# Optimization experiments

Hardware: AMD Instinct MI355X
Metric: run time of the kernel (lower is better)

The kernel has to match this reference:

```python
import math
import jax, jax.numpy as jnp
from jax import lax

D_MODEL = 2048
BATCH = 4
SEQ = 2048
DEPTH = 4

GRID_W = 64
CTX_LEN = 256
N_MIXERS = 4
DEEPNORM_ALPHA = (2 * DEPTH) ** 0.25
DEEPNORM_BETA = (8 * DEPTH) ** -0.25
LN_EPS = 1e-5
ADA_CHUNKS = 6
D_FF = 4 * D_MODEL
BLOCK = 128
ROPE_BASE = 10000.0
NEG_INF = -1e30

LRU_WIDTH = D_MODEL
LRU_BLOCK_W = 256
LRU_BLOCKS = LRU_WIDTH // LRU_BLOCK_W
LRU_CONV_W = 4
LRU_C = 8.0

DIF_HEADS = 16
DIF_DH = 64
DIF_DV = 2 * DIF_DH

RET_HEADS = 8
RET_DK = D_MODEL // RET_HEADS
RET_DV = 2 * RET_DK
RET_CHUNK = 128

SWA_HEADS = 32
SWA_KV_HEADS = 8
SWA_GROUP = SWA_HEADS // SWA_KV_HEADS
SWA_DH = 64
WINDOW = 128

F32 = jnp.float32


def layer_norm(x, g, b):
    xf = x.astype(F32)
    mu = jnp.mean(xf, -1, keepdims=True)
    var = jnp.mean(jnp.square(xf - mu), -1, keepdims=True)
    y = (xf - mu) * lax.rsqrt(var + LN_EPS)
    return (y * g.astype(F32) + b.astype(F32)).astype(x.dtype)


def rms_norm(x, g=None):
    xf = x.astype(F32)
    y = xf * lax.rsqrt(jnp.mean(jnp.square(xf), -1, keepdims=True) + LN_EPS)
    if g is not None:
        y = y * g.astype(F32)
    return y.astype(x.dtype)


def axial_rope_tables(rows, head_dim):
    row = jnp.repeat(jnp.arange(rows, dtype=F32), GRID_W)
    col = jnp.tile(jnp.arange(GRID_W, dtype=F32), rows)
    half = head_dim // 2
    inv_freq = ROPE_BASE ** (-jnp.arange(0, half, 2, dtype=F32) / half)
    ang_r = row[:, None] * inv_freq[None, :]
    ang_c = col[:, None] * inv_freq[None, :]
    ang = jnp.concatenate([ang_r, ang_r, ang_c, ang_c], -1)
    return jnp.cos(ang), jnp.sin(ang)


def apply_rope(x, cos, sin):
    shape = (1, cos.shape[0]) + (1,) * (x.ndim - 3) + (cos.shape[1],)
    x1, x2, x3, x4 = jnp.split(x, 4, axis=-1)
    rot = jnp.concatenate([-x2, x1, -x4, x3], -1)
    return (x * cos.reshape(shape) + rot * sin.reshape(shape)).astype(x.dtype)


def squared_relu_mlp(u, w1, w2):
    return jnp.square(jax.nn.relu(u @ w1)) @ w2


def depthwise_conv_centred(x, w, b):
    k = w.shape[0]
    left = k // 2
    right = k - 1 - left
    y = lax.conv_general_dilated(x, w[:, None, :], (1,), [(left, right)],
                                 dimension_numbers=('NWC', 'WIO', 'NWC'),
                                 feature_group_count=x.shape[-1])
    return y + b


def block_diag(x, w):
    nb, bw, _ = w.shape
    xb = x.reshape(x.shape[:-1] + (nb, bw))
    return jnp.einsum('bsnc,ncd->bsnd', xb, w).reshape(x.shape)


def rglru_coeffs(xc, w_gate, b_gate, lam):
    r = jax.nn.sigmoid((block_diag(xc, w_gate[0]) + b_gate[0]).astype(F32))
    i = jax.nn.sigmoid((block_diag(xc, w_gate[1]) + b_gate[1]).astype(F32))
    log_a = -LRU_C * r * jax.nn.softplus(-lam.astype(F32))
    a = jnp.exp(log_a)
    b = jnp.sqrt(-jnp.expm1(2.0 * log_a)) * (i * xc.astype(F32))
    return a, b


def linear_scan(a, b, h0=None):
    def combine(left, right):
        return left[0] * right[0], right[0] * left[1] + right[1]
    a_cum, h = lax.associative_scan(combine, (a, b), axis=1)
    if h0 is not None:
        h = h + a_cum * h0[:, None, :]
    return h


def rglru_direction(x_c, x_l, w_gate, b_gate, lam, reverse):
    fl = (lambda t: jnp.flip(t, 1)) if reverse else (lambda t: t)
    a_c, b_c = rglru_coeffs(fl(x_c), w_gate, b_gate, lam)
    h_c = linear_scan(a_c, b_c)
    a_l, b_l = rglru_coeffs(fl(x_l), w_gate, b_gate, lam)
    h_l = linear_scan(a_l, b_l, h_c[:, -1])
    return fl(h_c), fl(h_l)


def rglru_mixer(u_lat, u_ctx, w_in, conv_w, conv_b, gate_w, gate_b, lam, w_out, ctx_out):
    def branches(u):
        gate_br, rec_br = jnp.split(u @ w_in, 2, -1)
        return jax.nn.gelu(gate_br), depthwise_conv_centred(rec_br, conv_w, conv_b)
    gate_c, x_c = branches(u_ctx)
    gate_l, x_l = branches(u_lat)
    hc_f, hl_f = rglru_direction(x_c, x_l, gate_w[0], gate_b[0], lam[0], False)
    hc_b, hl_b = rglru_direction(x_c, x_l, gate_w[1], gate_b[1], lam[1], True)
    y_lat = (gate_l * (hl_f + hl_b).astype(gate_l.dtype)) @ w_out
    if not ctx_out:
        return y_lat, None
    y_ctx = (gate_c * (hc_f + hc_b).astype(gate_c.dtype)) @ w_out
    return y_lat, y_ctx


def diff_attention_mixer(u_lat, u_ctx, w_qkv, lam, subln, w_out, cos, sin, layer_idx, ctx_out):
    B, S, _ = u_lat.shape
    scale = DIF_DH ** -0.5
    lam_init = 0.8 - 0.6 * math.exp(-0.3 * layer_idx)
    lam_full = (jnp.exp(jnp.sum(lam[0] * lam[1]).astype(F32))
                - jnp.exp(jnp.sum(lam[2] * lam[3]).astype(F32)) + lam_init)

    def proj(u):
        q, k, v = jnp.split(u @ w_qkv, 3, -1)
        n = u.shape[:2]
        return (q.reshape(n + (DIF_HEADS, 2, DIF_DH)), k.reshape(n + (DIF_HEADS, 2, DIF_DH)),
                v.reshape(n + (DIF_HEADS, DIF_DV)))

    q_l, k_l, v_l = proj(u_lat)
    q_c, k_c, v_c = proj(u_ctx)
    q_l = apply_rope(q_l, cos, sin)
    k_l = apply_rope(k_l, cos, sin)
    k_all = jnp.concatenate([k_l, k_c], 1)
    v_all = jnp.concatenate([v_l, v_c], 1)

    def attend(q, k, v):
        s = jnp.einsum('bqhmd,bkhmd->bhmqk', q, k).astype(F32) * scale
        p = jax.nn.softmax(s, -1)
        attn = p[:, :, 0] - lam_full * p[:, :, 1]
        return jnp.einsum('bhqk,bkhe->bqhe', attn.astype(v.dtype), v)

    def finish(o):
        o = rms_norm(o, subln) * (1.0 - lam_init)
        return o.reshape(o.shape[:2] + (DIF_HEADS * DIF_DV,)) @ w_out

    nb = S // BLOCK
    q_blocks = jnp.moveaxis(q_l.reshape(B, nb, BLOCK, DIF_HEADS, 2, DIF_DH), 1, 0)
    o = lax.map(lambda qb: attend(qb, k_all, v_all), q_blocks)
    y_lat = finish(jnp.moveaxis(o, 0, 1).reshape(B, S, DIF_HEADS, DIF_DV))
    if not ctx_out:
        return y_lat, None
    y_ctx = finish(attend(q_c, k_c, v_c))
    return y_lat, y_ctx


def retention_log_decays():
    log_gf = jnp.log1p(-jnp.exp2(-5.0 - jnp.arange(RET_HEADS, dtype=F32)))
    return log_gf, log_gf[::-1]


def retention_intra(q, k, v, log_gf, log_gb):
    C = q.shape[2]
    idx = jnp.arange(C)
    rel = (idx[:, None] - idx[None, :]).astype(F32)
    lg = jnp.where(rel[None] >= 0, log_gf[:, None, None], log_gb[:, None, None])
    decay = jnp.exp(jnp.abs(rel)[None] * lg)
    s = jnp.einsum('bnihd,bnjhd->bnhij', q, k) * decay
    return jnp.einsum('bnhij,bnjhe->bnihe', s, v)


def retention_inter(q, k, v, log_g, state0=None):
    B, N, C, H, dk = q.shape
    dv = v.shape[-1]
    pos = jnp.arange(C, dtype=F32)[:, None]
    q_dec = jnp.exp((pos + 1.0) * log_g)
    k_dec = jnp.exp((C - 1.0 - pos) * log_g)
    c_dec = jnp.exp(C * log_g)[:, None, None]
    if state0 is None:
        state0 = jnp.zeros((B, H, dk, dv), F32)

    def step(R, xs):
        qc, kc, vc = xs
        out = jnp.einsum('bihd,bhde->bihe', qc * q_dec[:, :, None], R)
        R = c_dec * R + jnp.einsum('bjhd,bjhe->bhde', kc * k_dec[:, :, None], vc)
        return R, out

    R, out = lax.scan(step, state0, (jnp.moveaxis(q, 1, 0), jnp.moveaxis(k, 1, 0), jnp.moveaxis(v, 1, 0)))
    return jnp.moveaxis(out, 0, 1), R


def retention_mixer(u_lat, u_ctx, w_qkvg, w_out, ctx_out):
    log_gf, log_gb = retention_log_decays()

    def proj(u):
        q, k, v, g = jnp.split(u @ w_qkvg, [D_MODEL, 2 * D_MODEL, 2 * D_MODEL + RET_HEADS * RET_DV], -1)
        n = u.shape[:2]
        q = q.reshape(n + (RET_HEADS, RET_DK)).astype(F32) * (RET_DK ** -0.5)
        k = k.reshape(n + (RET_HEADS, RET_DK)).astype(F32)
        v = v.reshape(n + (RET_HEADS, RET_DV)).astype(F32)
        return q, k, v, g

    def chunks(t):
        return t.reshape((t.shape[0], t.shape[1] // RET_CHUNK, RET_CHUNK) + t.shape[2:])

    def unchunk(t):
        return t.reshape((t.shape[0], t.shape[1] * t.shape[2]) + t.shape[3:])

    def rev(t):
        return jnp.flip(t, 1)

    def finish(q, k, v, g, inter_f, inter_b):
        B, S = q.shape[:2]
        o = unchunk(retention_intra(chunks(q), chunks(k), chunks(v), log_gf, log_gb) + inter_f) + rev(unchunk(inter_b))
        o = rms_norm(o).reshape(B, S, RET_HEADS * RET_DV)
        return (jax.nn.silu(g) * o.astype(g.dtype)) @ w_out

    q_c, k_c, v_c, g_c = proj(u_ctx)
    q_l, k_l, v_l, g_l = proj(u_lat)
    inter_cf, s_f = retention_inter(chunks(q_c), chunks(k_c), chunks(v_c), log_gf)
    inter_cb, s_b = retention_inter(chunks(rev(q_c)), chunks(rev(k_c)), chunks(rev(v_c)), log_gb)
    inter_lf, _ = retention_inter(chunks(q_l), chunks(k_l), chunks(v_l), log_gf, s_f)
    inter_lb, _ = retention_inter(chunks(rev(q_l)), chunks(rev(k_l)), chunks(rev(v_l)), log_gb, s_b)
    y_lat = finish(q_l, k_l, v_l, g_l, inter_lf, inter_lb)
    if not ctx_out:
        return y_lat, None
    y_ctx = finish(q_c, k_c, v_c, g_c, inter_cf, inter_cb)
    return y_lat, y_ctx


def window_gqa_mixer(u_lat, u_ctx, w_qkv, sink, w_out, cos, sin, ctx_out):
    B, S, _ = u_lat.shape
    L = u_ctx.shape[1]
    scale = SWA_DH ** -0.5

    def proj(u):
        q, k, v = jnp.split(u @ w_qkv, [SWA_HEADS * SWA_DH, (SWA_HEADS + SWA_KV_HEADS) * SWA_DH], -1)
        n = u.shape[:2]
        return (q.reshape(n + (SWA_KV_HEADS, SWA_GROUP, SWA_DH)), k.reshape(n + (SWA_KV_HEADS, SWA_DH)),
                v.reshape(n + (SWA_KV_HEADS, SWA_DH)))

    q_l, k_l, v_l = proj(u_lat)
    q_c, k_c, v_c = proj(u_ctx)
    q_l = apply_rope(q_l, cos, sin)
    k_l = apply_rope(k_l, cos, sin)
    sink_hg = sink.astype(F32).reshape(SWA_KV_HEADS, SWA_GROUP)

    def softmax_with_sink(s):
# ... rest of the reference not shown
```

## Files before the change

kernel.hip:

```cpp
#include <hip/hip_runtime.h>
#include <cstdio>
#include <cstdint>

#ifndef MK_MULTI
#define MK_MULTI 0
#endif

#define LAS __attribute__((address_space(3)))
#define GAS __attribute__((address_space(1)))
typedef unsigned short bf16_t;
typedef short bf16x8 __attribute__((ext_vector_type(8)));
typedef float f32x4 __attribute__((ext_vector_type(4)));
typedef float f32x2 __attribute__((ext_vector_type(2)));
typedef float f32x16 __attribute__((ext_vector_type(16)));
typedef unsigned u32x4 __attribute__((ext_vector_type(4)));
typedef unsigned u32x2 __attribute__((ext_vector_type(2)));

constexpr int D = 2048, NB = 4, SEQ = 2048, CTX = 256, DEPTH = 4, FF = 8192;
constexpr int RL = NB * SEQ, RC = NB * CTX, R = RL + RC;
constexpr int NTOK = SEQ + CTX;
constexpr float LN_EPS = 1e-5f;
constexpr float ALPHA = 1.681792830507429f;
constexpr float LOG2E = 1.4426950408889634f;
constexpr int MODW = 6 * D;

constexpr size_t MiB = (size_t)1 << 20;
constexpr size_t WS_CTL = 0, CTL_BYTES = 1 * MiB;
constexpr size_t WS_MOD = 1 * MiB;
constexpr size_t WS_SP = 2 * MiB;
constexpr size_t WS_PART = 3 * MiB;
constexpr size_t WS_W = 11 * MiB;
constexpr size_t W_LRU_IN = WS_W, W_LRU_G = WS_W + 16 * MiB, W_LRU_OUT = WS_W + 20 * MiB, W_DIF_QKV = WS_W + 28 * MiB, W_DIF_OUT = WS_W + 52 * MiB,
                 W_RET_QKVG = WS_W + 60 * MiB, W_RET_OUT = WS_W + 108 * MiB, W_SWA_QKV = WS_W + 124 * MiB, W_SWA_OUT = WS_W + 136 * MiB,
                 W_MLP1 = WS_W + 144 * MiB, W_MLP2 = WS_W + 272 * MiB;
constexpr size_t WS_H = 411 * MiB, WS_T = 483 * MiB, WS_U = 555 * MiB, WS_X = 591 * MiB;
constexpr size_t X_ACT = WS_X;
constexpr size_t X_GG = WS_X, X_REC = WS_X + 36 * MiB, X_XCB = WS_X + 108 * MiB, X_XCF = WS_X + 144 * MiB, X_AB = WS_X + 216 * MiB, X_BB = WS_X + 360 * MiB,
                 X_CARRY = WS_X + 504 * MiB, X_YIN = WS_X + 512 * MiB;
constexpr size_t X_Q1 = WS_X, X_K1 = WS_X + 36 * MiB, X_VT1 = WS_X + 72 * MiB, X_OD = WS_X + 108 * MiB, X_DO = WS_X + 252 * MiB;
constexpr size_t X_Q2 = WS_X, X_K2 = WS_X + 36 * MiB, X_KTF = WS_X + 72 * MiB, X_KTB = WS_X + 108 * MiB, X_A3 = WS_X + 144 * MiB, X_B3 = WS_X + 252 * MiB,
                 X_KVT = WS_X + 468 * MiB, X_O2 = X_KVT, X_RO = WS_X, X_SG = WS_T;
constexpr size_t X_Q3 = WS_X, X_K3 = WS_X + 36 * MiB, X_VT3 = WS_X + 48 * MiB, X_AO = WS_X + 60 * MiB;
constexpr size_t X_PARTK = WS_X + 160 * MiB;
constexpr size_t WS_END = WS_X + 756 * MiB;

__device__ __forceinline__ unsigned cvt_pk_bf16(float lo, float hi) { unsigned r; asm volatile("v_cvt_pk_bf16_f32 %0, %1, %2" : "=v"(r) : "v"(lo), "v"(hi)); return r; }
__device__ __forceinline__ bf16_t f2bf(float x) { return (bf16_t)(cvt_pk_bf16(x, 0.f) & 0xffffu); }
__device__ __forceinline__ u32x2 pk4(f32x4 v) { u32x2 w; w.x = cvt_pk_bf16(v[0], v[1]); w.y = cvt_pk_bf16(v[2], v[3]); return w; }
__device__ __forceinline__ float bf2f(bf16_t u) { return __uint_as_float(((unsigned)u) << 16); }
__device__ __forceinline__ float ex2(float x) { return __builtin_amdgcn_exp2f(x); }
__device__ __forceinline__ float rcpf(float x) { return __builtin_amdgcn_rcpf(x); }
__device__ __forceinline__ float sigmoidf(float x) { return rcpf(1.f + ex2(-x * LOG2E)); }
__device__ __forceinline__ float siluf(float x) { return x * sigmoidf(x); }
__device__ __forceinline__ float gelu_tanh(float x) { const float z = 0.7978845608028654f * (x + 0.044715f * x * x * x); return x * rcpf(1.f + ex2(-2.f * LOG2E * z)); }
__device__ __forceinline__ int mod_row(int row) { return row < RL ? (row >> 11) : 4; }
__device__ __forceinline__ float wave_sum(float v) {
#pragma unroll
    for (int o = 1; o < 64; o <<= 1) v += __shfl_xor(v, o);
    return v;
}
__device__ __forceinline__ float ret_log2g(int h) {
    const float x = ex2(-5.f - (float)h);
    const float s = x * (1.f + x * (0.5f + x * (1.f / 3.f + x * (0.25f + x * (0.2f + x * (1.f / 6.f + x * (1.f / 7.f)))))));
    return -s * LOG2E;
}

namespace pg8 {
constexpr int BM = 256, BK = 64, HALF = 128, HTB = HALF * BK * 2, STAGE_BYTES = 8 * HTB, NXCD = 8, WGM = 8;
__host__ __device__ __forceinline__ int lds_byte(int r, int c) { const int st = (r >> 4) * 2 + (c >> 5), rr = r & 15, cc = c & 31, ob = rr * 64 + cc * 2; return st * 1024 + (ob ^ (((ob >> 9) & 1) << 5)); }
__host__ __device__ __forceinline__ void stage_rc(int b, int& Rr, int& C) { const int st = b / 1024, sb = b % 1024, swz = sb ^ (((sb >> 9) & 1) << 5); Rr = (st >> 1) * 16 + swz / 64; C = (st & 1) * 32 + (swz % 64) / 2; }

struct Unit { const char* a; const char* b; int pm, pn, nt, aux; };

template <class Map> struct Order {
    int nM, nN, nwg, G, c, nt; Map map;
    __device__ __forceinline__ void init(int nM_, int nN_, int G_, int c_, int K_, const Map& m) { nM = nM_; nN = nN_; nwg = nM_ * nN_; G = G_; c = c_; nt = K_ / BK; map = m; }
    __device__ __forceinline__ bool next(int i, Unit& u) const {
        const long Lx = (long)i * G + c; if (Lx >= nwg) return false;
        int wgid = (int)Lx; { const int q = nwg / NXCD, r = nwg % NXCD, xcd = wgid % NXCD, off = wgid / NXCD; wgid = (xcd < r ? xcd * (q + 1) : r * (q + 1) + (xcd - r) * q) + off; }
        const int nig = WGM * nN, gid = wgid / nig, fm = gid * WGM, gsz = (nM - fm) < WGM ? (nM - fm) : WGM;
        u.pm = fm + ((wgid % nig) % gsz); u.pn = (wgid % nig) / gsz; u.nt = nt; u.aux = 0; map(u); return true;
    }
};

template <class Epi, class Sched, bool ALIGN_EPI>
__device__ __forceinline__ void gemm_phase(LAS unsigned char* lds, const int tid, const int K, const int lda, const int ldb, const Sched& S, const Epi& E) {
    const int wid = __builtin_amdgcn_readfirstlane(tid >> 6), lane = tid & 63, wr = wid >> 2, wc = wid & 3, fr = lane & 15, fq = lane >> 4;
    unsigned voffA[2], voffB[2];
#pragma unroll
// ... 111 lines not shown
        u.pm = nfullM + cp; u.pn = pn; u.nt = K / 512; u.aux = 1 + ks;
        u.a = A + ((size_t)u.pm * 256 * K + ks * (K / 8)) * 2; u.b = W + ((size_t)pn * 256 * K + ks * (K / 8)) * 2; return true;
    }
};
struct EpiResid {
    const float* H; float* T; const float* gate; float* PARTK;
    __device__ __forceinline__ void operator()(const Acc& acc, const Unit& u, int wr, int wc, int fr, int fq) const {
        if (u.aux == 0) {
            EPI_ROWS(ai, m) { const int row = u.pm * 256 + ai * 128 + wr * 64 + m * 16 + fr; const float* gp = gate + (size_t)mod_row(row) * MODW;
                EPI_COLS(bj, n) { const int col = u.pn * 256 + bj * 128 + wc * 32 + n * 16 + fq * 4; const size_t o = (size_t)row * D + col;
                    const f32x4 h = *(const f32x4*)(H + o), g = *(const f32x4*)(gp + col); *(f32x4*)(T + o) = h * ALPHA + g * acc[ai][bj][m][n]; }
                asm volatile("" ::: "memory"); }
        } else {
            float* pb = PARTK + (size_t)(u.aux - 1) * RC * D;
            EPI_ROWS(ai, m) { const int row = u.pm * 256 + ai * 128 + wr * 64 + m * 16 + fr - RL;
                EPI_COLS(bj, n) { const int col = u.pn * 256 + bj * 128 + wc * 32 + n * 16 + fq * 4; *(f32x4*)(pb + (size_t)row * D + col) = acc[ai][bj][m][n]; } }
        }
    }
};
struct EpiMlpUp {
    bf16_t* O;
    __device__ __forceinline__ void operator()(const Acc& acc, const Unit& u, int wr, int wc, int fr, int fq) const {
        EPI_ROWS(ai, m) { const int row = u.pm * 256 + ai * 128 + wr * 64 + m * 16 + fr;
            EPI_COLS(bj, n) { const int col = u.pn * 256 + bj * 128 + wc * 32 + n * 16 + fq * 4; f32x4 v = acc[ai][bj][m][n];
#pragma unroll
                for (int j = 0; j < 4; ++j) { const float r = fmaxf(v[j], 0.f); v[j] = r * r; }
                *(u32x2*)(O + (size_t)row * FF + col) = pk4(v); } }
    }
};
struct EpiLruIn {
    bf16_t* GG; float* REC;
    __device__ __forceinline__ void operator()(const Acc& acc, const Unit& u, int wr, int wc, int fr, int fq) const {
        const bool isg = u.pn < 8;
        EPI_ROWS(ai, m) { const int row = u.pm * 256 + ai * 128 + wr * 64 + m * 16 + fr;
            EPI_COLS(bj, n) { const int col = (u.pn & 7) * 256 + bj * 128 + wc * 32 + n * 16 + fq * 4; f32x4 v = acc[ai][bj][m][n];
                if (isg) {
#pragma unroll
                    for (int j = 0; j < 4; ++j) v[j] = gelu_tanh(v[j]);
                    *(u32x2*)(GG + (size_t)row * D + col) = pk4(v);
                } else *(f32x4*)(REC + (size_t)row * D + col) = v; } }
    }
};
struct EpiLruGate {
    const float* XCF; const float* gb; const float* SP; float* AB; float* BB;
    __device__ __forceinline__ void operator()(const Acc& acc, const Unit& u, int wr, int wc, int fr, int fq) const {
        const int half = u.pn & 1, blk = (u.pn >> 1) & 7, dir = u.pn >> 4;
        EPI_ROWS(ai, m) { const int row = u.pm * 256 + ai * 128 + wr * 64 + m * 16 + fr;
#pragma unroll
            for (int n = 0; n < 2; ++n) { const int ch = blk * 256 + half * 128 + wc * 32 + n * 16 + fq * 4;
                const f32x4 br = *(const f32x4*)(gb + (dir * 2 + 0) * D + ch), bi = *(const f32x4*)(gb + (dir * 2 + 1) * D + ch), sp = *(const f32x4*)(SP + dir * D + ch);
                const f32x4 xc = *(const f32x4*)(XCF + (size_t)row * D + ch); const f32x4 rp = acc[ai][0][m][n] + br, ip = acc[ai][1][m][n] + bi; f32x4 av, bv;
#pragma unroll
                for (int j = 0; j < 4; ++j) { const float r = sigmoidf(rp[j]), ig = sigmoidf(ip[j]); const float la = sp[j] * r; const float a = ex2(la * LOG2E); const float y = 2.f * la;
                    const float om = (y > -0.1f) ? -(y * (1.f + y * (0.5f + y * (1.f / 6.f + y * (1.f / 24.f + y * (1.f / 120.f)))))) : (1.f - ex2(y * LOG2E));
                    av[j] = a; bv[j] = sqrtf(fmaxf(om, 0.f)) * ig * xc[j]; }
                const size_t o = ((size_t)dir * R + row) * D + ch; *(f32x4*)(AB + o) = av; *(f32x4*)(BB + o) = bv; }
            asm volatile("" ::: "memory"); }
    }
};
struct EpiQKV {
    bf16_t* Q; bf16_t* K; bf16_t* VT; int kcols, vshift, vheads;
    __device__ __forceinline__ void operator()(const Acc& acc, const Unit& u, int wr, int wc, int fr, int fq) const {
        const int col0 = u.pn * 256; const int type = col0 < D ? 0 : (col0 < D + kcols ? 1 : 2);
        if (type < 2) {
            float revf[4];
#pragma unroll
            for (int j = 0; j < 4; ++j) revf[j] = ex2(-(float)(fq * 4 + j) * (13.287712379549449f / 16.f)) * 0.15915494309189535f;
            const float qs = type == 0 ? 0.125f * LOG2E : 1.f;
            EPI_ROWS(ai, m) { const int row = u.pm * 256 + ai * 128 + wr * 64 + m * 16 + fr; const bool lat = row < RL; const int t = row & (SEQ - 1);
                const float pos = (wc & 1) ? (float)(t & 63) : (float)(t >> 6);
                float cs[4], sn[4];
#pragma unroll
                for (int j = 0; j < 4; ++j) { const float rv = pos * revf[j]; cs[j] = lat ? __builtin_amdgcn_cosf(rv) : 1.f; sn[j] = lat ? __builtin_amdgcn_sinf(rv) : 0.f; }
#pragma unroll
                for (int bj = 0; bj < 2; ++bj) { const f32x4 x0 = acc[ai][bj][m][0], x1 = acc[ai][bj][m][1]; f32x4 y0, y1;
#pragma unroll
                    for (int j = 0; j < 4; ++j) { y0[j] = (x0[j] * cs[j] - x1[j] * sn[j]) * qs; y1[j] = (x1[j] * cs[j] + x0[j] * sn[j]) * qs; }
                    const int col = col0 + bj * 128 + wc * 32 + fq * 4;
                    if (type == 0) { bf16_t* p = Q + (size_t)row * D + col; *(u32x2*)p = pk4(y0); *(u32x2*)(p + 16) = pk4(y1); }
                    else { bf16_t* p = K + (size_t)row * kcols + (col - D); *(u32x2*)p = pk4(y0); *(u32x2*)(p + 16) = pk4(y1); } } }
        } else {
            EPI_ROWS(ai, m) { const int row = u.pm * 256 + ai * 128 + wr * 64 + m * 16 + fr; const bool lat = row < RL;
                const int b = lat ? (row >> 11) : ((row - RL) >> 8), tk = lat ? (row & (SEQ - 1)) : (SEQ + ((row - RL) & (CTX - 1)));
                EPI_COLS(bj, n) { const int vc = col0 - D - kcols + bj * 128 + wc * 32 + n * 16 + fq * 4; const int hh = vc >> vshift, e = vc & ((1 << vshift) - 1);
                    bf16_t* p = VT + ((size_t)(b * vheads + hh) * (1 << vshift) + e) * NTOK + tk; const f32x4 v = acc[ai][bj][m][n];
#pragma unroll
                    for (int j = 0; j < 4; ++j) p[(size_t)j * NTOK] = f2bf(v[j]); } }
        }
    }
};
struct EpiRetQKVG {
    bf16_t* Q2; bf16_t* K2; bf16_t* KTf; bf16_t* KTb; bf16_t* A3; bf16_t* B3; bf16_t* SG;
    __device__ __forceinline__ void operator()(const Acc& acc, const Unit& u, int wr, int wc, int fr, int fq) const {
        const int pn = u.pn;
        if (pn < 8) { const int h = pn; const float lgf = ret_log2g(h), lgb = ret_log2g(7 - h);
            EPI_ROWS(ai, m) { const int pos = ai * 128 + wr * 64 + m * 16 + fr; const int row = u.pm * 256 + pos; const float df = ex2((float)(pos + 1) * lgf), db = ex2((float)(256 - pos) * lgb);
                EPI_COLS(bj, n) { const int d = bj * 128 + wc * 32 + n * 16 + fq * 4; const f32x4 q = acc[ai][bj][m][n] * 0.0625f;
                    *(u32x2*)(Q2 + (size_t)row * D + h * 256 + d) = pk4(q); bf16_t* ap = A3 + ((size_t)row * 8 + h) * 768 + d;
                    *(u32x2*)ap = pk4(q * df); *(u32x2*)(ap + 256) = pk4(q * db); } }
        } else if (pn < 16) { const int h = pn - 8; const float lgf = ret_log2g(h), lgb = ret_log2g(7 - h);
            EPI_ROWS(ai, m) { const int pos = ai * 128 + wr * 64 + m * 16 + fr; const int row = u.pm * 256 + pos; const float df = ex2((float)(255 - pos) * lgf), db = ex2((float)pos * lgb);
                EPI_COLS(bj, n) { const int d = bj * 128 + wc * 32 + n * 16 + fq * 4; const f32x4 k = acc[ai][bj][m][n];
                    *(u32x2*)(K2 + (size_t)row * D + h * 256 + d) = pk4(k); const size_t to = (((size_t)u.pm * 8 + h) * 256 + d) * 256 + pos;
#pragma unroll
                    for (int j = 0; j < 4; ++j) { KTf[to + j * 256] = f2bf(k[j] * df); KTb[to + j * 256] = f2bf(k[j] * db); } } }
        } else if (pn < 32) { const int h = (pn - 16) >> 1, half = (pn - 16) & 1;
            EPI_ROWS(ai, m) { const int pos = ai * 128 + wr * 64 + m * 16 + fr;
// ... 362 lines not shown
        tr_job(INP(I_SOUT), D, D, (bf16_t*)(ws + W_SWA_OUT), scr, lane, gw, NGW, base);
#pragma unroll 1
        for (int l = 0; l < DEPTH; ++l) {
            tr_job(INP(I_W1) + (size_t)l * D * FF, D, FF, (bf16_t*)(ws + W_MLP1) + (size_t)l * D * FF, scr, lane, gw, NGW, base);
            tr_job(INP(I_W2) + (size_t)l * D * FF, FF, D, (bf16_t*)(ws + W_MLP2) + (size_t)l * D * FF, scr, lane, gw, NGW, base);
        }
        __syncthreads();
        } SEAM(0);
    }
    if (IN(1)) { REPLOOP(1) { PH_BEGIN();
        for (size_t i = gtid; i < (size_t)4 * 5 * MODW; i += NGT) { const int n = (int)(i % MODW); const int l = (int)(i / (5 * MODW));
            float s = INP(I_ADAB)[l * MODW + n];
#pragma unroll
            for (int ks = 0; ks < 8; ++ks) s += PART[(size_t)ks * 4 * 5 * MODW + i];
            MOD[i] = s; }
        for (size_t i = gtid; i < 2 * D; i += NGT) { const float lam = INP(I_LLAM)[i]; const float x = ex2(-lam * LOG2E);
            const float sp = x < 0.05f ? x * (1.f + x * (-0.5f + x * (1.f / 3.f + x * (-0.25f + x * (0.2f - x * (1.f / 6.f)))))) : logf(1.f + x);
            SP[i] = -8.f * sp; }
        } SEAM(1);
    }
    if (IN(2)) { REPLOOP(2) { PH_BEGIN();
        for (size_t i = gtid; i < (size_t)R * (D / 4); i += NGT) { const int row = (int)(i >> 9), c4 = (int)(i & 511) * 4;
            const f32x4 v = row < RL ? *(const f32x4*)(INP(I_X) + (size_t)row * D + c4) : *(const f32x4*)(INP(I_CTX) + (size_t)(row - RL) * D + c4);
            const float* mp = MOD + (size_t)mod_row(row) * MODW; const f32x4 sh = *(const f32x4*)(mp + c4), sc = *(const f32x4*)(mp + D + c4);
            *(f32x4*)(Hs + (size_t)row * D + c4) = v; *(u32x2*)(Us + (size_t)row * D + c4) = pk4(v * (sc + 1.f) + sh); }
        } SEAM(2);
    }

#pragma unroll 1
    for (int layer = 0; layer < DEPTH; ++layer) {
        const int Lb = 3 + 12 * layer;
        const int nrows = layer == DEPTH - 1 ? RL : R;
#define LAYER_VARS() const float* modl = MOD + (size_t)layer * 5 * MODW; (void)modl; \
        const bf16_t* YIN = (const bf16_t*)(ws + (layer == 0 ? X_YIN : layer == 1 ? X_DO : layer == 2 ? X_RO : X_AO)); (void)YIN; \
        const bf16_t* WOUT = (const bf16_t*)(ws + (layer == 0 ? W_LRU_OUT : layer == 1 ? W_DIF_OUT : layer == 2 ? W_RET_OUT : W_SWA_OUT)); (void)WOUT;

        if (layer == 0) {
#define LRU_VARS() bf16_t* GG = (bf16_t*)(ws + X_GG); float* REC = (float*)(ws + X_REC); bf16_t* XCB = (bf16_t*)(ws + X_XCB); float* XCF = (float*)(ws + X_XCF); \
            float* AB = (float*)(ws + X_AB); float* BB = (float*)(ws + X_BB); float* CAR = (float*)(ws + X_CARRY); bf16_t* YO = (bf16_t*)(ws + X_YIN); \
            (void)GG; (void)REC; (void)XCB; (void)XCF; (void)AB; (void)BB; (void)CAR; (void)YO;
            if (IN(Lb + 0)) { REPLOOP(Lb + 0) { PH_BEGIN(); ph_lru_in(lds, tid, ws, G, bid); } SEAM(Lb + 0); }
            if (IN(Lb + 1)) { REPLOOP(Lb + 1) { PH_BEGIN(); LRU_VARS();
                const float* cw = INP(I_LCW); const float* cb = INP(I_LCB);
                for (size_t i = gtid; i < (size_t)R * (D / 4); i += NGT) { const int row = (int)(i >> 9), c4 = (int)(i & 511) * 4;
                    const int t = row < RL ? (row & (SEQ - 1)) : ((row - RL) & (CTX - 1)), len = row < RL ? SEQ : CTX;
                    f32x4 a = *(const f32x4*)(cb + c4);
#pragma unroll
                    for (int k = 0; k < 4; ++k) { const int tt = t + k - 2; if (tt >= 0 && tt < len) a += *(const f32x4*)(cw + k * D + c4) * *(const f32x4*)(REC + (size_t)(row + k - 2) * D + c4); }
                    *(f32x4*)(XCF + (size_t)row * D + c4) = a; *(u32x2*)(XCB + (size_t)row * D + c4) = pk4(a); }
                } SEAM(Lb + 1);
            }
            if (IN(Lb + 2)) { REPLOOP(Lb + 2) { PH_BEGIN(); ph_lru_gate(lds, tid, ws, INP(I_LGB), G, bid); } SEAM(Lb + 2); }
            if (IN(Lb + 3)) { REPLOOP(Lb + 3) { PH_BEGIN(); LRU_VARS();
                for (int task = gw; task < 2 * 4 * 36 * 32; task += NGW) {
                    const int g = task & 31, c = (task >> 5) % 36, b = ((task >> 5) / 36) & 3, dir = (task >> 5) / 144; const int ch = g * 64 + lane;
                    int row0, stp;
                    if (dir == 0) { row0 = c < 4 ? RL + b * CTX + 64 * c : b * SEQ + 64 * (c - 4); stp = 1; }
                    else { row0 = c < 4 ? RL + b * CTX + 255 - 64 * c : b * SEQ + 2047 - 64 * (c - 4); stp = -1; }
                    const float* ap = AB + ((size_t)dir * R + row0) * D + ch; const float* bp = BB + ((size_t)dir * R + row0) * D + ch; const long st = (long)stp * D;
                    float pa = 1.f, h = 0.f;
#pragma unroll 8
                    for (int s = 0; s < 64; ++s) { const float a = ap[s * st], bb = bp[s * st]; pa *= a; h = a * h + bb; }
                    float* cp = CAR + (((size_t)(dir * 4 + b) * 36 + c) * 2) * D + ch; cp[0] = pa; cp[D] = h;
                }
                } SEAM(Lb + 3);
            }
            if (IN(Lb + 4)) { REPLOOP(Lb + 4) { PH_BEGIN(); LRU_VARS();
                LAS float* hf = (LAS float*)(lds + wave * 16384);
                for (int task = gw; task < 4 * 36 * 32; task += NGW) {
                    const int g = task & 31, n = (task >> 5) % 36, b = (task >> 5) / 36; const int ch = g * 64 + lane;
                    const int rowa = n < 4 ? RL + b * CTX + 64 * n : b * SEQ + 64 * (n - 4);
                    const int cf = n, cbk = n < 4 ? 3 - n : 4 + (31 - (n - 4));
                    float h = 0.f;
                    { const float* cp = CAR + ((size_t)(0 * 4 + b) * 36 * 2) * D + ch; for (int c = 0; c < cf; ++c) h = cp[(size_t)(c * 2) * D] * h + cp[(size_t)(c * 2 + 1) * D]; }
                    { const float* ap = AB + ((size_t)rowa) * D + ch; const float* bp = BB + ((size_t)rowa) * D + ch;
#pragma unroll 8
                      for (int s = 0; s < 64; ++s) { h = ap[(size_t)s * D] * h + bp[(size_t)s * D]; hf[s * 64 + lane] = h; } }
                    h = 0.f;
                    { const float* cp = CAR + ((size_t)(1 * 4 + b) * 36 * 2) * D + ch; for (int c = 0; c < cbk; ++c) h = cp[(size_t)(c * 2) * D] * h + cp[(size_t)(c * 2 + 1) * D]; }
                    { const float* ap = AB + ((size_t)R + rowa) * D + ch; const float* bp = BB + ((size_t)R + rowa) * D + ch;
#pragma unroll 8
                      for (int s = 63; s >= 0; --s) { h = ap[(size_t)s * D] * h + bp[(size_t)s * D]; const size_t o = (size_t)(rowa + s) * D + ch; YO[o] = f2bf(bf2f(GG[o]) * (hf[s * 64 + lane] + h)); } }
                }
                } SEAM(Lb + 4);
            }
        } else if (layer == 1) {
            if (IN(Lb + 0)) { REPLOOP(Lb + 0) { PH_BEGIN(); ph_qkv(lds, tid, ws, 0, G, bid); } SEAM(Lb + 0); }
            if (IN(Lb + 1)) { REPLOOP(Lb + 1) { PH_BEGIN(); ph_attn_dif(lds, tid, ws, G, bid); } SEAM(Lb + 1); }
            if (IN(Lb + 2)) { REPLOOP(Lb + 2) { PH_BEGIN(); float* OD = (float*)(ws + X_OD); bf16_t* DO = (bf16_t*)(ws + X_DO);
                const float* dl = INP(I_DLAM); const float lam_init = 0.8f - 0.6f * 0.7408182206817179f;
                const float s1 = wave_sum(dl[lane] * dl[64 + lane]), s2 = wave_sum(dl[128 + lane] * dl[192 + lane]);
                const float lamf = expf(s1) - expf(s2) + lam_init;
                const f32x4 sub = *(const f32x4*)(INP(I_DSUB) + ((lane & 31) * 4)) * (1.f - lam_init);
                for (int row = gw; row < R; row += NGW) {
#pragma unroll
                    for (int j = 0; j < 8; ++j) { const size_t o = (size_t)row * D + j * 256 + lane * 4; const f32x4 v = *(const f32x4*)(OD + o) - *(const f32x4*)(OD + (size_t)R * D + o) * lamf;
                        float ss = (v[0] * v[0] + v[1] * v[1]) + (v[2] * v[2] + v[3] * v[3]);
#pragma unroll
                        for (int x = 1; x < 32; x <<= 1) ss += __shfl_xor(ss, x);
                        const float rs = 1.f / sqrtf(ss * (1.f / 128.f) + LN_EPS);
                        *(u32x2*)(DO + o) = pk4(v * rs * sub); }
                }
                } SEAM(Lb + 2);
            }
        } else if (layer == 2) {
            if (IN(Lb + 0)) { REPLOOP(Lb + 0) { PH_BEGIN(); ph_ret_qkvg(lds, tid, ws, G, bid); } SEAM(Lb + 0); }
            if (IN(Lb + 1)) { REPLOOP(Lb + 1) { PH_BEGIN(); ph_ret_s(lds, tid, ws, G, bid); } SEAM(Lb + 1); }
            if (IN(Lb + 2)) { REPLOOP(Lb + 2) { PH_BEGIN(); ph_ret_kv(lds, tid, ws, G, bid); } SEAM(Lb + 2); }
            if (IN(Lb + 3)) { REPLOOP(Lb + 3) { PH_BEGIN(); bf16_t* B3 = (bf16_t*)(ws + X_B3); float* KVT = (float*)(ws + X_KVT);
                for (size_t i = gtid; i < (size_t)64 * 32768; i += NGT) { const int e4 = (int)(i & 32767), hd = (int)(i >> 15) & 15, b = (int)(i >> 19);
                    const int h = hd >> 1, dir = hd & 1; const int dv = e4 >> 6, dk = (e4 & 63) * 4;
                    const float cdec = ex2(256.f * ret_log2g(dir ? 7 - h : h));
                    f32x4 acc = {0.f, 0.f, 0.f, 0.f};
#pragma unroll 1
                    for (int s = 0; s < 9; ++s) { const int pm = s == 0 ? 32 + b : (dir == 0 ? b * 8 + (s - 1) : b * 8 + (8 - s));
                        *(u32x2*)(B3 + (((size_t)pm * 8 + h) * 512 + dv) * 768 + dir * 256 + dk) = pk4(acc);
                        acc = acc * cdec + *(const f32x4*)(KVT + (((size_t)pm * 16 + hd) * 512 + dv) * 256 + dk); }
                }
                } SEAM(Lb + 3);
            }
            if (IN(Lb + 4)) { REPLOOP(Lb + 4) { PH_BEGIN(); ph_ret_out(lds, tid, ws, G, bid); } SEAM(Lb + 4); }
            if (IN(Lb + 5)) { REPLOOP(Lb + 5) { PH_BEGIN(); float* O2 = (float*)(ws + X_O2); bf16_t* RO = (bf16_t*)(ws + X_RO); bf16_t* SG = (bf16_t*)(ws + X_SG);
                for (int row = gw; row < R; row += NGW) {
#pragma unroll
                    for (int hh = 0; hh < 8; ++hh) { const size_t o = (size_t)row * 4096 + hh * 512 + lane * 4; const f32x4 v0 = *(const f32x4*)(O2 + o), v1 = *(const f32x4*)(O2 + o + 256);
                        const float ss = wave_sum((v0[0] * v0[0] + v0[1] * v0[1]) + (v0[2] * v0[2] + v0[3] * v0[3]) + (v1[0] * v1[0] + v1[1] * v1[1]) + (v1[2] * v1[2] + v1[3] * v1[3]));
                        const float rs = 1.f / sqrtf(ss * (1.f / 512.f) + LN_EPS);
                        const u32x2 g0 = *(const u32x2*)(SG + o), g1 = *(const u32x2*)(SG + o + 256);
                        f32x4 ga, gb2; ga[0] = __uint_as_float(g0.x << 16); ga[1] = __uint_as_float(g0.x & 0xffff0000u); ga[2] = __uint_as_float(g0.y << 16); ga[3] = __uint_as_float(g0.y & 0xffff0000u);
                        gb2[0] = __uint_as_float(g1.x << 16); gb2[1] = __uint_as_float(g1.x & 0xffff0000u); gb2[2] = __uint_as_float(g1.y << 16); gb2[3] = __uint_as_float(g1.y & 0xffff0000u);
                        *(u32x2*)(RO + o) = pk4(v0 * rs * ga); *(u32x2*)(RO + o + 256) = pk4(v1 * rs * gb2); }
                }
                } SEAM(Lb + 5);
            }
        } else {
            if (IN(Lb + 0)) { REPLOOP(Lb + 0) { PH_BEGIN(); ph_qkv(lds, tid, ws, 1, G, bid); } SEAM(Lb + 0); }
            if (IN(Lb + 1)) { REPLOOP(Lb + 1) { PH_BEGIN(); ph_attn_swa(lds, tid, ws, INP(I_SSINK), G, bid); } SEAM(Lb + 1); }
// ... 8 lines not shown
            }
            const int pid = Lb + (which == 0 ? 8 : 11);
            if (IN(pid)) { REPLOOP(pid) { PH_BEGIN(); LAYER_VARS();
                const float* lg = INP(I_LNG) + (size_t)(layer * 2 + which) * D; const float* lb = INP(I_LNB) + (size_t)(layer * 2 + which) * D;
                const bool fin = (layer == DEPTH - 1 && which == 1);
                const float* mbase = which == 0 ? modl + 3 * D : modl + 5 * MODW;
                for (int t = gw; t < 2048; t += NGW) {
                  int r0, nr, rc = -1;
                  if (nrows == RL) { r0 = 4 * t; nr = 4; } else if (t < 1024) { rc = RL + t; r0 = 3 * t; nr = 3; } else { r0 = 3072 + (t - 1024) * 5; nr = 5; }
#pragma unroll 1
                  for (int q = (rc >= 0 ? -1 : 0); q < nr; ++q) { const int row = q < 0 ? rc : r0 + q;
                    const float* tp = Ts + (size_t)row * D + lane * 4;
                    f32x4 v[8]; float s = 0.f;
if (row < RL) {
#pragma unroll
                        for (int j = 0; j < 8; ++j) v[j] = *(const f32x4*)(tp + 256 * j);
                    } else {
                        const float* hp0 = Hs + (size_t)row * D + lane * 4; const float* gp = modl + 4 * MODW + (which == 0 ? 2 : 5) * D + lane * 4;
                        const float* pk = (const float*)(ws + X_PARTK) + (size_t)(row - RL) * D + lane * 4;
#pragma unroll
                        for (int j = 0; j < 8; ++j) { f32x4 a = *(const f32x4*)(pk + 256 * j);
#pragma unroll
                            for (int ks = 1; ks < 8; ++ks) a += *(const f32x4*)(pk + (size_t)ks * RC * D + 256 * j);
                            v[j] = *(const f32x4*)(hp0 + 256 * j) * ALPHA + *(const f32x4*)(gp + 256 * j) * a; }
                    }
#pragma unroll
                    for (int j = 0; j < 8; ++j) s += (v[j][0] + v[j][1]) + (v[j][2] + v[j][3]);
                    const float mean = wave_sum(s) * (1.f / D); float s2 = 0.f;
#pragma unroll
                    for (int j = 0; j < 8; ++j) { v[j] = v[j] - mean; s2 += (v[j][0] * v[j][0] + v[j][1] * v[j][1]) + (v[j][2] * v[j][2] + v[j][3] * v[j][3]); }
                    const float rstd = 1.f / sqrtf(wave_sum(s2) * (1.f / D) + LN_EPS);
                    const float* mp = mbase + (size_t)mod_row(row) * MODW;
                    float* hp = (fin ? args.out : Hs) + (size_t)row * D + lane * 4;
#pragma unroll
                    for (int j = 0; j < 8; ++j) { const int c = lane * 4 + 256 * j; const f32x4 y = v[j] * rstd * *(const f32x4*)(lg + c) + *(const f32x4*)(lb + c);
                        *(f32x4*)(hp + 256 * j) = y;
                        if (!fin) { const f32x4 sh = *(const f32x4*)(mp + c), sc = *(const f32x4*)(mp + D + c); *(u32x2*)(Us + (size_t)row * D + c) = pk4(y * (sc + 1.f) + sh); } }
                  }
                }
                } SEAM(pid);
            }
        }
    }
#undef IN
#undef SEAM
}

__global__ void marker_kernel(float* out, int n, float v) { const int i = blockIdx.x * blockDim.x + threadIdx.x; if (i < n) out[i] = v; }

static bool phase_used(int ph) {
    if (ph < 3) return true;
    const int layer = (ph - 3) / 12, k = (ph - 3) % 12;
    if (k >= 7) return true;
    const int nmix[4] = {5, 3, 6, 2};
    return k < nmix[layer];
}

extern "C" void kernel_launch(void* const* d_in, const int* in_sizes, int n_in, void* d_out, int out_size, void* d_ws, size_t ws_size, hipStream_t stream) {
    static int grid = 0;
    if (grid == 0) {
        int dev = 0, cus = 0;
        if (hipGetDevice(&dev) != hipSuccess || hipDeviceGetAttribute(&cus, hipDeviceAttributeMultiprocessorCount, dev) != hipSuccess) { grid = -1; }
        else if (hipFuncSetAttribute((const void*)fwd, hipFuncAttributeMaxDynamicSharedMemorySize, LDS_BYTES) != hipSuccess) { fprintf(stderr, "kernel_launch: hipFuncSetAttribute failed\n"); grid = -1; }
        else { int per_cu = 0; (void)hipOccupancyMaxActiveBlocksPerMultiprocessor(&per_cu, (const void*)fwd, NTHR, LDS_BYTES); (void)hipGetLastError(); grid = cus; }
    }
    if (grid < 0 || n_in != 26 || out_size != RL * D || ws_size < WS_END) {
        fprintf(stderr, "kernel_launch: bad configuration (grid %d n_in %d out %d ws %zu need %zu)\n", grid, n_in, out_size, ws_size, (size_t)WS_END);
        hipLaunchKernelGGL(marker_kernel, dim3((out_size + 255) / 256), dim3(256), 0, stream, (float*)d_out, out_size, ws_size < WS_END ? 1000.f : 3000.f);
        return;
    }
    (void)hipMemsetAsync((char*)d_ws + WS_CTL, 0, CTL_BYTES, stream);
    Args a{};
    for (int i = 0; i < 26; ++i) a.in[i] = (const float*)d_in[i];
    a.out = (float*)d_out; a.ws = (unsigned char*)d_ws;
#if MK_MULTI
    for (int ph = 0; ph < NPHASE; ++ph) { if (!phase_used(ph)) continue; a.ph_lo = ph; a.ph_hi = ph + 1; hipLaunchKernelGGL(fwd, dim3(grid), dim3(NTHR), LDS_BYTES, stream, a); }
#else
    a.ph_lo = 0; a.ph_hi = NPHASE;
    hipLaunchKernelGGL(fwd, dim3(grid), dim3(NTHR), LDS_BYTES, stream, a);
#endif
}
```

Before: 6.007 ms.

## Restructure RG-LRU bidirectional scan into LDS block scan, carry pass, and elementwise combine

The two-phase RG-LRU scan becomes three phases. Each workgroup loads a 256-row by 64-channel tile of the a/b coefficients into LDS and runs a segmented scan. It writes per-row cumulative products and local states as bf16 plus per-tile carries. A small pass chains the carries across the 9 tiles per batch and direction, and a fully parallel elementwise phase combines forward and backward states with the gate. This replaces strided per-wave global loads and the sequential second scan with coalesced tile loads and a streaming combine, at the cost of an extra phase barrier, extra bf16 intermediate traffic, and precision loss from storing prefix products in bf16.

```diff
diff --git a/kernel.hip b/kernel.hip
--- a/kernel.hip
+++ b/kernel.hip
@@ -35,6 +35,7 @@
                  W_MLP1 = WS_W + 144 * MiB, W_MLP2 = WS_W + 272 * MiB;
 constexpr size_t WS_H = 411 * MiB, WS_T = 483 * MiB, WS_U = 555 * MiB, WS_X = 591 * MiB;
 constexpr size_t X_ACT = WS_X;
+constexpr size_t X_PC = WS_X + 36 * MiB, X_HL = WS_X + 144 * MiB, X_CIN = WS_X + 508 * MiB;
 constexpr size_t X_GG = WS_X, X_REC = WS_X + 36 * MiB, X_XCB = WS_X + 108 * MiB, X_XCF = WS_X + 144 * MiB, X_AB = WS_X + 216 * MiB, X_BB = WS_X + 360 * MiB,
                  X_CARRY = WS_X + 504 * MiB, X_YIN = WS_X + 512 * MiB;
 constexpr size_t X_Q1 = WS_X, X_K1 = WS_X + 36 * MiB, X_VT1 = WS_X + 72 * MiB, X_OD = WS_X + 108 * MiB, X_DO = WS_X + 252 * MiB;
@@ -252,7 +253,7 @@
                 const f32x4 xc = *(const f32x4*)(XCF + (size_t)row * D + ch); const f32x4 rp = acc[ai][0][m][n] + br, ip = acc[ai][1][m][n] + bi; f32x4 av, bv;
 #pragma unroll
                 for (int j = 0; j < 4; ++j) { const float r = sigmoidf(rp[j]), ig = sigmoidf(ip[j]); const float la = sp[j] * r; const float a = ex2(la * LOG2E); const float y = 2.f * la;
-                    const float om = (y > -0.1f) ? -(y * (1.f + y * (0.5f + y * (1.f / 6.f + y * (1.f / 24.f + y * (1.f / 120.f)))))) : (1.f - ex2(y * LOG2E));
+                    const float om_p = -(y * (1.f + y * (0.5f + y * (1.f / 6.f + y * (1.f / 24.f + y * (1.f / 120.f)))))), om_e = 1.f - ex2(y * LOG2E); const float om = (y > -0.1f) ? om_p : om_e;
                     av[j] = a; bv[j] = sqrtf(fmaxf(om, 0.f)) * ig * xc[j]; }
                 const size_t o = ((size_t)dir * R + row) * D + ch; *(f32x4*)(AB + o) = av; *(f32x4*)(BB + o) = bv; }
             asm volatile("" ::: "memory"); }
@@ -721,37 +722,51 @@
             }
             if (IN(Lb + 2)) { REPLOOP(Lb + 2) { PH_BEGIN(); ph_lru_gate(lds, tid, ws, INP(I_LGB), G, bid); } SEAM(Lb + 2); }
             if (IN(Lb + 3)) { REPLOOP(Lb + 3) { PH_BEGIN(); LRU_VARS();
-                for (int task = gw; task < 2 * 4 * 36 * 32; task += NGW) {
-                    const int g = task & 31, c = (task >> 5) % 36, b = ((task >> 5) / 36) & 3, dir = (task >> 5) / 144; const int ch = g * 64 + lane;
-                    int row0, stp;
-                    if (dir == 0) { row0 = c < 4 ? RL + b * CTX + 64 * c : b * SEQ + 64 * (c - 4); stp = 1; }
-                    else { row0 = c < 4 ? RL + b * CTX + 255 - 64 * c : b * SEQ + 2047 - 64 * (c - 4); stp = -1; }
-                    const float* ap = AB + ((size_t)dir * R + row0) * D + ch; const float* bp = BB + ((size_t)dir * R + row0) * D + ch; const long st = (long)stp * D;
-                    float pa = 1.f, h = 0.f;
+                LAS float* Al = (LAS float*)lds; LAS float* Bl = (LAS float*)(lds + 65536); LAS float* seg = (LAS float*)(lds + RING_BYTES + 1024);
+                bf16_t* PC = (bf16_t*)(ws + X_PC); bf16_t* HL = (bf16_t*)(ws + X_HL);
+                const int ch = tid & 63, sg = tid >> 6;
+#pragma unroll 1
+                for (int task = bid; task < 2 * 36 * 32; task += G) { const int cg = task & 31, pm = (task >> 5) % 36, dir = task / (36 * 32); const int ch0 = cg * 64;
+                    const float* ag = AB + ((size_t)dir * R + pm * 256) * D + ch0; const float* bg = BB + ((size_t)dir * R + pm * 256) * D + ch0;
+#pragma unroll
+                    for (int i = 0; i < 8; ++i) { const int e = tid + 512 * i, r = e >> 4, c4 = (e & 15) * 4;
+                        *(LAS f32x4*)(Al + r * 64 + c4) = *(const f32x4*)(ag + (size_t)r * D + c4); *(LAS f32x4*)(Bl + r * 64 + c4) = *(const f32x4*)(bg + (size_t)r * D + c4); }
+                    __syncthreads();
+                    float p = 1.f, h = 0.f;
 #pragma unroll 8
-                    for (int s = 0; s < 64; ++s) { const float a = ap[s * st], bb = bp[s * st]; pa *= a; h = a * h + bb; }
-                    float* cp = CAR + (((size_t)(dir * 4 + b) * 36 + c) * 2) * D + ch; cp[0] = pa; cp[D] = h;
+                    for (int i = 0; i < 32; ++i) { const int r = dir == 0 ? 32 * sg + i : 255 - (32 * sg + i); const float a = Al[r * 64 + ch], b = Bl[r * 64 + ch]; p *= a; h = a * h + b; Al[r * 64 + ch] = p; Bl[r * 64 + ch] = h; }
+                    seg[(sg * 64 + ch) * 2] = p; seg[(sg * 64 + ch) * 2 + 1] = h;
+                    __syncthreads();
+                    float cp = 1.f, chh = 0.f;
+                    for (int k = 0; k < sg; ++k) { const float sp_ = seg[(k * 64 + ch) * 2], sh_ = seg[(k * 64 + ch) * 2 + 1]; chh = sp_ * chh + sh_; cp *= sp_; }
+                    if (sg == 7) { float* cpz = CAR + ((size_t)(dir * 36 + pm) * 2) * D + ch0 + ch; cpz[0] = cp * p; cpz[D] = p * chh + h; }
+                    const size_t ob = ((size_t)dir * R + pm * 256) * D + ch0 + ch;
+#pragma unroll 8
+                    for (int i = 0; i < 32; ++i) { const int r = dir == 0 ? 32 * sg + i : 255 - (32 * sg + i); const float pl = Al[r * 64 + ch], hl = Bl[r * 64 + ch];
+                        PC[ob + (size_t)r * D] = f2bf(pl * cp); HL[ob + (size_t)r * D] = f2bf(hl + pl * chh); }
+                    __syncthreads();
                 }
                 } SEAM(Lb + 3);
             }
             if (IN(Lb + 4)) { REPLOOP(Lb + 4) { PH_BEGIN(); LRU_VARS();
-                LAS float* hf = (LAS float*)(lds + wave * 16384);
-                for (int task = gw; task < 4 * 36 * 32; task += NGW) {
-                    const int g = task & 31, n = (task >> 5) % 36, b = (task >> 5) / 36; const int ch = g * 64 + lane;
-                    const int rowa = n < 4 ? RL + b * CTX + 64 * n : b * SEQ + 64 * (n - 4);
-                    const int cf = n, cbk = n < 4 ? 3 - n : 4 + (31 - (n - 4));
+                float* CIN = (float*)(ws + X_CIN);
+                for (size_t i = gtid; i < (size_t)NB * 2 * D; i += NGT) { const int ch = (int)(i & (D - 1)), dir = (int)(i >> 11) & 1, b = (int)(i >> 12);
                     float h = 0.f;
-                    { const float* cp = CAR + ((size_t)(0 * 4 + b) * 36 * 2) * D + ch; for (int c = 0; c < cf; ++c) h = cp[(size_t)(c * 2) * D] * h + cp[(size_t)(c * 2 + 1) * D]; }
-                    { const float* ap = AB + ((size_t)rowa) * D + ch; const float* bp = BB + ((size_t)rowa) * D + ch;
-#pragma unroll 8
-                      for (int s = 0; s < 64; ++s) { h = ap[(size_t)s * D] * h + bp[(size_t)s * D]; hf[s * 64 + lane] = h; } }
-                    h = 0.f;
-                    { const float* cp = CAR + ((size_t)(1 * 4 + b) * 36 * 2) * D + ch; for (int c = 0; c < cbk; ++c) h = cp[(size_t)(c * 2) * D] * h + cp[(size_t)(c * 2 + 1) * D]; }
-                    { const float* ap = AB + ((size_t)R + rowa) * D + ch; const float* bp = BB + ((size_t)R + rowa) * D + ch;
-#pragma unroll 8
-                      for (int s = 63; s >= 0; --s) { h = ap[(size_t)s * D] * h + bp[(size_t)s * D]; const size_t o = (size_t)(rowa + s) * D + ch; YO[o] = f2bf(bf2f(GG[o]) * (hf[s * 64 + lane] + h)); } }
-                }
+#pragma unroll 1
+                    for (int s = 0; s < 9; ++s) { const int pm = s == 0 ? 32 + b : (dir == 0 ? b * 8 + (s - 1) : b * 8 + (8 - s));
+                        CIN[((size_t)dir * 36 + pm) * D + ch] = h; const float* cp = CAR + ((size_t)(dir * 36 + pm) * 2) * D + ch; h = cp[0] * h + cp[D]; } }
                 } SEAM(Lb + 4);
+            }
+            if (IN(Lb + 5)) { REPLOOP(Lb + 5) { PH_BEGIN(); LRU_VARS();
+                const float* CIN = (const float*)(ws + X_CIN); const bf16_t* PC = (const bf16_t*)(ws + X_PC); const bf16_t* HL = (const bf16_t*)(ws + X_HL);
+                for (size_t i = gtid; i < (size_t)R * (D / 4); i += NGT) { const int row = (int)(i >> 9), c4 = (int)(i & 511) * 4, pm = row >> 8; const size_t o = (size_t)row * D + c4;
+                    const u32x2 pf = *(const u32x2*)(PC + o), hf = *(const u32x2*)(HL + o), pb = *(const u32x2*)(PC + (size_t)R * D + o), hb = *(const u32x2*)(HL + (size_t)R * D + o), gg = *(const u32x2*)(GG + o);
+                    const f32x4 cf = *(const f32x4*)(CIN + (size_t)pm * D + c4), cb = *(const f32x4*)(CIN + ((size_t)36 + pm) * D + c4);
+#define UNPK(w) (f32x4){__uint_as_float((w).x << 16), __uint_as_float((w).x & 0xffff0000u), __uint_as_float((w).y << 16), __uint_as_float((w).y & 0xffff0000u)}
+                    const f32x4 y = UNPK(gg) * ((UNPK(hf) + UNPK(pf) * cf) + (UNPK(hb) + UNPK(pb) * cb));
+#undef UNPK
+                    *(u32x2*)(YO + o) = pk4(y); }
+                } SEAM(Lb + 5);
             }
         } else if (layer == 1) {
             if (IN(Lb + 0)) { REPLOOP(Lb + 0) { PH_BEGIN(); ph_qkv(lds, tid, ws, 0, G, bid); } SEAM(Lb + 0); }
@@ -866,7 +881,7 @@
     if (ph < 3) return true;
     const int layer = (ph - 3) / 12, k = (ph - 3) % 12;
     if (k >= 7) return true;
-    const int nmix[4] = {5, 3, 6, 2};
+    const int nmix[4] = {6, 3, 6, 2};
     return k < nmix[layer];
 }
 
```

After: 5.763 ms. 4.1% less time.
